# Kernel tuning notes

Hardware: AMD Instinct MI355X
Metric: run time of the kernel (lower is better)

The kernel has to match this reference:

```python
"""Two-layer hybrid decoder trunk (causal), forward over all positions.

Layer 0 (even): one combined q/k/v projection over 16 heads of width 64; heads 0-7 run
  stick-breaking attention (no positional encoding, strictly causal), heads 8-15 run
  MoBA block-sparse attention (rotary q/k, 256-key blocks, top-3 past blocks + own block).
  Head outputs are concatenated and mapped by one output projection.
Layer 1 (odd): forgetting attention (FoX), 16 heads, data-dependent per-head forget gates
  taken from the same combined input projection; no rotary.
Every layer: x += mixer(rmsnorm(x)); x += memory cross-attention (4 heads) into rmsnorm(mem);
  x += gated MLP with causal depthwise width-3 convolution between up-projection and activation.
Final RMSNorm.

Inputs: x (BATCH, SEQ, D_MODEL) f32, mem (BATCH, 256, D_MODEL) f32, positions (BATCH, SEQ) int32,
  plus per-layer parameters. Output: (BATCH, SEQ, D_MODEL).
"""
import jax, jax.numpy as jnp
from jax import lax

D_MODEL = 1024
BATCH = 1
SEQ = 16384
DEPTH = 2

HEAD_DIM = 64
N_HEADS = D_MODEL // HEAD_DIM
N_SB_HEADS = N_HEADS // 2
N_FOX_HEADS = N_HEADS
Q_BLOCK = 128
MOBA_BLOCK = 256
MOBA_TOPK = 3
ROPE_THETA = 10000.0
MEM_LEN = 256
XA_HEADS = 4
XA_HEAD_DIM = 64
XA_DIM = XA_HEADS * XA_HEAD_DIM
D_FF = 2816
CONV_WIDTH = 3
RMS_EPS = 1e-6
NEG_INF = -1e9
N_EVEN = (DEPTH + 1) // 2
N_ODD = DEPTH // 2


def rmsnorm(x, g):
    xf = x.astype(jnp.float32)
    y = xf * lax.rsqrt(jnp.mean(xf * xf, axis=-1, keepdims=True) + RMS_EPS)
    return (y * g.astype(jnp.float32)).astype(x.dtype)


def rope(x, positions):
    half = HEAD_DIM // 2
    inv_freq = ROPE_THETA ** (-jnp.arange(half, dtype=jnp.float32) / half)
    ang = positions.astype(jnp.float32)[:, None, :, None] * inv_freq
    cos, sin = jnp.cos(ang), jnp.sin(ang)
    xf = x.astype(jnp.float32)
    x1, x2 = xf[..., :half], xf[..., half:]
    return jnp.concatenate([x1 * cos - x2 * sin, x2 * cos + x1 * sin], axis=-1).astype(x.dtype)


def to_chunks(a):
    B, H, S = a.shape[:3]
    a = a.reshape((B, H, S // Q_BLOCK, Q_BLOCK) + a.shape[3:])
    return jnp.moveaxis(a, 2, 0)


def from_chunks(o):
    n, B, H, qb, dh = o.shape
    return jnp.moveaxis(o, 0, 2).reshape(B, H, n * qb, dh)


def stick_breaking_attention(q, k, v):
    S, dh = q.shape[2], q.shape[3]
    scale = dh ** -0.5
    key_pos = jnp.arange(S)

    def block(args):
        qb, start = args
        z = jnp.einsum('bhtd,bhsd->bhts', qb, k).astype(jnp.float32) * scale
        qpos = start + jnp.arange(Q_BLOCK)
        past = key_pos[None, :] < qpos[:, None]
        log_beta = jax.nn.log_sigmoid(z)
        log_1mb = jnp.where(past, log_beta - z, 0.0)
        tail = lax.cumsum(log_1mb, axis=3, reverse=True) - log_1mb
        a = jnp.where(past, jnp.exp(log_beta + tail), 0.0)
        return jnp.einsum('bhts,bhsd->bhtd', a.astype(v.dtype), v)

    starts = jnp.arange(S // Q_BLOCK) * Q_BLOCK
    return from_chunks(lax.map(block, (to_chunks(q), starts)))


def moba_attention(q, k, v):
    B, H, S, dh = q.shape
    scale = dh ** -0.5
    nb = -(-S // MOBA_BLOCK)
    pad = nb * MOBA_BLOCK - S
    kb = jnp.pad(k, ((0, 0), (0, 0), (0, pad), (0, 0))).reshape(B, H, nb, MOBA_BLOCK, dh)
    vb = jnp.pad(v, ((0, 0), (0, 0), (0, pad), (0, 0))).reshape(B, H, nb, MOBA_BLOCK, dh)
    k_mean = jnp.mean(kb.astype(jnp.float32), axis=3)
    n_sel = min(MOBA_TOPK, nb)
    bi = jnp.arange(B)[:, None, None, None]
    hi = jnp.arange(H)[None, :, None, None]
    blk_ids = jnp.arange(nb)

    def block(args):
        qb, start = args
        own = start // MOBA_BLOCK
        qpos = start + jnp.arange(Q_BLOCK)
        gate = jnp.einsum('bhtd,bhnd->bhtn', qb.astype(jnp.float32), k_mean)
        gate = jnp.where(blk_ids < own, gate, NEG_INF)
        _, idx = lax.top_k(gate, n_sel)
        valid = jnp.arange(n_sel) < own
        kg = kb[bi, hi, idx]
        vg = vb[bi, hi, idx]
        s_sel = jnp.einsum('bhtd,bhtnkd->bhtnk', qb, kg).astype(jnp.float32) * scale
        s_sel = jnp.where(valid[:, None], s_sel, NEG_INF).reshape(B, H, Q_BLOCK, n_sel * MOBA_BLOCK)
        k_own = lax.dynamic_index_in_dim(kb, own, axis=2, keepdims=False)
        v_own = lax.dynamic_index_in_dim(vb, own, axis=2, keepdims=False)
        s_own = jnp.einsum('bhtd,bhkd->bhtk', qb, k_own).astype(jnp.float32) * scale
        own_pos = own * MOBA_BLOCK + jnp.arange(MOBA_BLOCK)
        s_own = jnp.where(own_pos[None, :] <= qpos[:, None], s_own, NEG_INF)
        p = jax.nn.softmax(jnp.concatenate([s_sel, s_own], axis=-1), axis=-1).astype(v.dtype)
        p_sel = p[..., :n_sel * MOBA_BLOCK].reshape(B, H, Q_BLOCK, n_sel, MOBA_BLOCK)
        p_own = p[..., n_sel * MOBA_BLOCK:]
        return (jnp.einsum('bhtnk,bhtnkd->bhtd', p_sel, vg)
                + jnp.einsum('bhtk,bhkd->bhtd', p_own, v_own))

    starts = jnp.arange(S // Q_BLOCK) * Q_BLOCK
    return from_chunks(lax.map(block, (to_chunks(q), starts)))


def forgetting_attention(q, k, v, log_f):
    S, dh = q.shape[2], q.shape[3]
    scale = dh ** -0.5
    key_pos = jnp.arange(S)
    c = lax.cumsum(log_f, axis=2)

    def block(args):
        qb, cb, start = args
        qpos = start + jnp.arange(Q_BLOCK)
        s = (jnp.einsum('bhtd,bhsd->bhts', qb, k).astype(jnp.float32) * scale
             + cb[..., None] - c[:, :, None, :])
        s = jnp.where(key_pos[None, :] <= qpos[:, None], s, NEG_INF)
        p = jax.nn.softmax(s, axis=-1).astype(v.dtype)
        return jnp.einsum('bhts,bhsd->bhtd', p, v)

    starts = jnp.arange(S // Q_BLOCK) * Q_BLOCK
    return from_chunks(lax.map(block, (to_chunks(q), to_chunks(c), starts)))


def split_heads(a, n_heads):
    B, S, _ = a.shape
    return a.reshape(B, S, n_heads, HEAD_DIM).transpose(0, 2, 1, 3)


def merge_heads(o):
    B, H, S, dh = o.shape
    return o.transpose(0, 2, 1, 3).reshape(B, S, H * dh)


def sb_moba_mixer(h, positions, w_in, w_out):
    qkv = h @ w_in
    q = split_heads(qkv[..., :D_MODEL], N_HEADS)
    k = split_heads(qkv[..., D_MODEL:2 * D_MODEL], N_HEADS)
    v = split_heads(qkv[..., 2 * D_MODEL:], N_HEADS)
    o_sb = stick_breaking_attention(q[:, :N_SB_HEADS], k[:, :N_SB_HEADS], v[:, :N_SB_HEADS])
    o_moba = moba_attention(rope(q[:, N_SB_HEADS:], positions),
                            rope(k[:, N_SB_HEADS:], positions), v[:, N_SB_HEADS:])
    return merge_heads(jnp.concatenate([o_sb, o_moba], axis=1)) @ w_out


def fox_mixer(h, w_in, b_f, w_out):
    proj = h @ w_in
    q = split_heads(proj[..., :D_MODEL], N_FOX_HEADS)
    k = split_heads(proj[..., D_MODEL:2 * D_MODEL], N_FOX_HEADS)
    v = split_heads(proj[..., 2 * D_MODEL:3 * D_MODEL], N_FOX_HEADS)
    f_logit = (proj[..., 3 * D_MODEL:] + b_f).astype(jnp.float32)
    log_f = jax.nn.log_sigmoid(f_logit).transpose(0, 2, 1)
    return merge_heads(forgetting_attention(q, k, v, log_f)) @ w_out


def memory_cross_attention(h, mem_h, w_q, w_kv, w_out):
    B, S, _ = h.shape
    M = mem_h.shape[1]
    q = (h @ w_q).reshape(B, S, XA_HEADS, XA_HEAD_DIM)
    kv = (mem_h @ w_kv).reshape(B, M, 2, XA_HEADS, XA_HEAD_DIM)
    k, v = kv[:, :, 0], kv[:, :, 1]
    s = jnp.einsum('bshd,bmhd->bhsm', q, k).astype(jnp.float32) * (XA_HEAD_DIM ** -0.5)
    p = jax.nn.softmax(s, axis=-1).astype(h.dtype)
    o = jnp.einsum('bhsm,bmhd->bshd', p, v).reshape(B, S, XA_DIM)
    return o @ w_out


def conv_ffn(h, w_up, conv_w, conv_b, w_down):
    S = h.shape[1]
    u = h @ w_up
    up = jnp.pad(u, ((0, 0), (CONV_WIDTH - 1, 0), (0, 0)))
    c = conv_b
    for i in range(CONV_WIDTH):
        c = c + up[:, i:i + S] * conv_w[i]
    gate, val = c[..., :D_FF], c[..., D_FF:]
    return (jax.nn.silu(gate) * val) @ w_down


def setup_inputs(seed: int = 0) -> dict:
    key = jax.random.key(seed)
    ks = jax.random.split(key, 24)
    nrm = lambda k, shape, s: jax.random.normal(k, shape, jnp.float32) * s
    D = D_MODEL
    positions = jnp.broadcast_to(jnp.arange(SEQ, dtype=jnp.int32)[None, :], (BATCH, SEQ))
    fox_b_f = (jnp.broadcast_to(jnp.linspace(1.0, 4.0, N_FOX_HEADS, dtype=jnp.float32), (N_ODD, N_FOX_HEADS))
               + nrm(ks[9], (N_ODD, N_FOX_HEADS), 0.1))
    return {
        "x": nrm(ks[0], (BATCH, SEQ, D), 1.0),
        "mem": nrm(ks[1], (BATCH, MEM_LEN, D), 1.0),
        "positions": positions,
        "norm_mix_g": 1.0 + nrm(ks[2], (DEPTH, D), 0.02),
        "norm_xa_g": 1.0 + nrm(ks[3], (DEPTH, D), 0.02),
        "norm_mem_g": 1.0 + nrm(ks[4], (DEPTH, D), 0.02),
        "norm_ffn_g": 1.0 + nrm(ks[5], (DEPTH, D), 0.02),
        "ab_w_in": nrm(ks[6], (N_EVEN, D, 3 * D), D ** -0.5),
        "ab_w_out": nrm(ks[7], (N_EVEN, D, D), D ** -0.5),
        "fox_w_in": nrm(ks[8], (N_ODD, D, 3 * D + N_FOX_HEADS), D ** -0.5),
        "fox_b_f": fox_b_f,
        "fox_w_out": nrm(ks[10], (N_ODD, D, D), D ** -0.5),
        "xa_w_q": nrm(ks[11], (DEPTH, D, XA_DIM), D ** -0.5),
        "xa_w_kv": nrm(ks[12], (DEPTH, D, 2 * XA_DIM), D ** -0.5),
        "xa_w_out": nrm(ks[13], (DEPTH, XA_DIM, D), XA_DIM ** -0.5),
        "ffn_w_up": nrm(ks[14], (DEPTH, D, 2 * D_FF), D ** -0.5),
        "ffn_conv_w": nrm(ks[15], (DEPTH, CONV_WIDTH, 2 * D_FF), CONV_WIDTH ** -0.5),
        "ffn_conv_b": nrm(ks[16], (DEPTH, 2 * D_FF), 0.02),
        "ffn_w_down": nrm(ks[17], (DEPTH, D_FF, D), D_FF ** -0.5),
        "final_norm_g": 1.0 + nrm(ks[18], (D,), 0.02),
    }


def reference(x, mem, positions, norm_mix_g, norm_xa_g, norm_mem_g, norm_ffn_g,
              ab_w_in, ab_w_out, fox_w_in, fox_b_f, fox_w_out,
              xa_w_q, xa_w_kv, xa_w_out, ffn_w_up, ffn_conv_w, ffn_conv_b, ffn_w_down,
              final_norm_g):
    h = x
    for layer in range(DEPTH):
        n = layer // 2
        hn = rmsnorm(h, norm_mix_g[layer])
        if layer % 2 == 0:
            h = h + sb_moba_mixer(hn, positions, ab_w_in[n], ab_w_out[n])
        else:
            h = h + fox_mixer(hn, fox_w_in[n], fox_b_f[n], fox_w_out[n])
        h = h + memory_cross_attention(rmsnorm(h, norm_xa_g[layer]), rmsnorm(mem, norm_mem_g[layer]),
                                       xa_w_q[layer], xa_w_kv[layer], xa_w_out[layer])
        h = h + conv_ffn(rmsnorm(h, norm_ffn_g[layer]), ffn_w_up[layer], ffn_conv_w[layer],
                         ffn_conv_b[layer], ffn_w_down[layer])
    return rmsnorm(h, final_norm_g)
```

## Files before the change

kernel.hip:

```cpp
#include <hip/hip_runtime.h>
#include <hip/hip_cooperative_groups.h>
#include <cstdio>
#include <cstdint>
namespace cg = cooperative_groups;
namespace pg8 {
#define PG8_LAS __attribute__((address_space(3)))
typedef unsigned short bf16_t;
typedef short bf16x8 __attribute__((ext_vector_type(8)));
typedef float f32x4 __attribute__((ext_vector_type(4)));
typedef unsigned u32x4 __attribute__((ext_vector_type(4)));
constexpr int BM = 256, BK = 64, HALF = 128, HTB = HALF * BK * 2  , STAGE_BYTES = 8 * HTB, NXCD = 8, WGM = 8;

__host__ __device__ __forceinline__ int lds_byte(int r, int c) { const int st = (r >> 4) * 2 + (c >> 5), rr = r & 15, cc = c & 31, ob = rr * 64 + cc * 2; return st * 1024 + (ob ^ (((ob >> 9) & 1) << 5)); }
__host__ __device__ __forceinline__ void stage_rc(int b, int& R, int& C) { const int st = b / 1024, sb = b % 1024, swz = sb ^ (((sb >> 9) & 1) << 5); R = (st >> 1) * 16 + swz / 64; C = (st & 1) * 32 + (swz % 64) / 2; }
__host__ __device__ __forceinline__ int perm32(int rho) { const int n = rho >> 4, i = rho & 15; return 8 * (i >> 2) + 4 * n + (i & 3); }

struct Unit { int pm, pn; };
struct Gemm { const bf16_t* A; const bf16_t* Bt; int M, N, K; int a_w1, a_h, a_t; };

struct StaticOrder {
    int nM, nN, nwg, G, c;
    __host__ __device__ void init(int M, int N, int G_, int c_) { nM = M / BM; nN = N / BM; nwg = nM * nN; G = G_; c = c_; }
    __host__ __device__ bool next(int i, Unit& u) const {
        const long L = (long)i * G + c; if (L >= nwg) return false;
// ... 346 lines not shown
        LAS unsigned short* vt_ = (LAS unsigned short*)(bb_ + KB_BYTES + (8 * wid) * VT_STRIDE + lane * 2); \
        vt_[0 * 72] = (unsigned short)(vreg.x & 0xffffu); vt_[1 * 72] = (unsigned short)(vreg.x >> 16); vt_[2 * 72] = (unsigned short)(vreg.y & 0xffffu); vt_[3 * 72] = (unsigned short)(vreg.y >> 16); \
        vt_[4 * 72] = (unsigned short)(vreg.z & 0xffffu); vt_[5 * 72] = (unsigned short)(vreg.z >> 16); vt_[6 * 72] = (unsigned short)(vreg.w & 0xffffu); vt_[7 * 72] = (unsigned short)(vreg.w >> 16); \
        if (MODE == M_FOX) { if (tid < 64) ((LAS float*)(bb_ + KB_BYTES + VT_BYTES))[tid] = creg; } } while (0)
    LOADT(0, k1, v1, c1); if (NT > 1) LOADT(1, k2, v2, c2); if (NT > 2) LOADT(2, k3, v3, c3);
    STORET(0, k1, v1, c1);
    __syncthreads();
    const int kperm = (r32 & ~15) | (r32 & 3) | ((r32 & 4) << 1) | ((r32 & 8) >> 1);
    bool prev_active = false; int prevbuf = 0; bf16x8 pkP0 = (bf16x8){0, 0, 0, 0, 0, 0, 0, 0}, pkP1 = pkP0, pkP2 = pkP0, pkP3 = pkP0;
    for (int i0 = 0; i0 < NT; i0 += 3) {
        { const int i = i0 + 0; if (i >= NT) break;
        const int key0 = KEY0(i);
        if (i + 3 < NT) LOADT(i + 3, k1, v1, c1);
        LAS unsigned char* buf = lds + 0 * BUF_BYTES;
        bool active;
        if (MODE == M_XA) active = true;
        else if (MODE == M_MOBA) active = (i < 4) ? (key0 <= w0 + 31) : (((wmask >> ((i - 4) >> 2)) & 1ull) != 0ull);
        else active = key0 <= w0 + 31;
        if (active) {
            f32x16 p0, p1;
#pragma unroll
            for (int r = 0; r < 16; ++r) { p0[r] = 0.f; p1[r] = 0.f; }
            LAS unsigned char* kb = buf + kperm * 16 + hi * 1024;
            bf16x8 kf[8];
            if (MODE != M_FOX) {
#pragma unroll
            for (int d0 = 0; d0 < 4; ++d0) {
                const bf16x8 kf0 = *(const LAS bf16x8*)(kb + d0 * 2048), kf1 = *(const LAS bf16x8*)(kb + d0 * 2048 + 512);
                p0 = __builtin_amdgcn_mfma_f32_32x32x16_bf16(kf0, qr[d0], p0, 0, 0, 0);
                p1 = __builtin_amdgcn_mfma_f32_32x32x16_bf16(kf1, qr[d0], p1, 0, 0, 0);
            }
            } else {
#pragma unroll
                for (int d0 = 0; d0 < 4; ++d0) { kf[2 * d0] = *(const LAS bf16x8*)(kb + d0 * 2048); kf[2 * d0 + 1] = *(const LAS bf16x8*)(kb + d0 * 2048 + 512); }
                __builtin_amdgcn_sched_barrier(0);
            }
        if (prev_active) {
            const LAS unsigned char* vb = lds + prevbuf + KB_BYTES + r32 * VT_STRIDE + hi * 16;
#define PVS(s, pk) do { const bf16x8 a0_ = *(const LAS bf16x8*)(vb + (s) * 32), a1_ = *(const LAS bf16x8*)(vb + 32 * VT_STRIDE + (s) * 32); \
            o0 = __builtin_amdgcn_mfma_f32_32x32x16_bf16(a0_, pk, o0, 0, 0, 0); o1 = __builtin_amdgcn_mfma_f32_32x32x16_bf16(a1_, pk, o1, 0, 0, 0); } while (0)
            PVS(0, pkP0); PVS(1, pkP1); PVS(2, pkP2); PVS(3, pkP3);
#undef PVS
        }
            if (MODE == M_FOX) {
                __builtin_amdgcn_sched_barrier(0);
#pragma unroll
                for (int d0 = 0; d0 < 4; ++d0) {
                    p0 = __builtin_amdgcn_mfma_f32_32x32x16_bf16(kf[2 * d0], qr[d0], p0, 0, 0, 0);
                    p1 = __builtin_amdgcn_mfma_f32_32x32x16_bf16(kf[2 * d0 + 1], qr[d0], p1, 0, 0, 0);
                }
            }
            const int kl = key0 + 8 * hi;
            if (MODE == M_SB) {
                const bool nm = key0 + 63 >= w0;
                f32x16 L0, L1; float gt[4];
#pragma unroll
                for (int g = 0; g < 4; ++g) gt[g] = 0.f;
#pragma unroll
                for (int r = 0; r < 16; ++r) {
                    { const float z2 = p0[r] * C2; p0[r] = z2; float l1 = -(fmaxf(z2, 0.f) + __builtin_amdgcn_logf(1.0f + __builtin_amdgcn_exp2f(-fabsf(z2))));
                      if (nm && !(kl + 16 * (r >> 3) + (r & 7) < row)) l1 = 0.f; L0[r] = l1; gt[r >> 3] += l1; }
                    { const float z2 = p1[r] * C2; p1[r] = z2; float l1 = -(fmaxf(z2, 0.f) + __builtin_amdgcn_logf(1.0f + __builtin_amdgcn_exp2f(-fabsf(z2))));
                      if (nm && !(kl + 32 + 16 * (r >> 3) + (r & 7) < row)) l1 = 0.f; L1[r] = l1; gt[2 + (r >> 3)] += l1; }
                }
                float pt[4], after[4]; float run = 0.f;
#pragma unroll
                for (int g = 0; g < 4; ++g) pt[g] = __shfl_xor(gt[g], 32);
#pragma unroll
                for (int g = 3; g >= 0; --g) { after[g] = run + (hi ? 0.f : pt[g]); run += gt[g] + pt[g]; }
#pragma unroll
                for (int g8 = 1; g8 >= 0; --g8) {
                    float s0 = T + after[g8], s1 = T + after[2 + g8];
#pragma unroll
                    for (int e = 7; e >= 0; --e) { const int r = 8 * g8 + e;
// ... 39 lines not shown
                        }
                        corr = 1.0f; l_run += (sa.x + sa.y) + (sb.x + sb.y);
                    } else {
                    float mx = -INFINITY;
#pragma unroll
                    for (int r = 0; r < 16; ++r) mx = fmaxf(mx, fmaxf(p0[r], p1[r]));
                    mx *= C2;
                    if (MODE == M_MOBA) mx = rowsel ? mx : -INFINITY;
                    mx = fmaxf(mx, __shfl_xor(mx, 32));
                    const float m_new = fmaxf(m_run, mx); corr = __builtin_amdgcn_exp2f(m_run - m_new); m_run = m_new;
                    const float off = (MODE == M_MOBA && !rowsel) ? -INFINITY : -m_new;
                    float s0 = 0.f, s1 = 0.f;
#pragma unroll
                    for (int r = 0; r < 16; ++r) { const float e0 = __builtin_amdgcn_exp2f(fmaf(p0[r], C2, off)), e1 = __builtin_amdgcn_exp2f(fmaf(p1[r], C2, off)); s0 += e0; s1 += e1; p0[r] = e0; p1[r] = e1; }
                    l_run = l_run * corr + (s0 + s1);
                    }
                }
                if (__any(corr != 1.0f)) {
#pragma unroll
                    for (int r = 0; r < 16; ++r) { o0[r] *= corr; o1[r] *= corr; }
                }
            }
            pkP0 = pack8(p0, 0); pkP1 = pack8(p0, 8); pkP2 = pack8(p1, 0); pkP3 = pack8(p1, 8);
            if (MODE == M_FOX) asm volatile("" :: "v"(kf[0]), "v"(kf[1]), "v"(kf[2]), "v"(kf[3]), "v"(kf[4]), "v"(kf[5]), "v"(kf[6]), "v"(kf[7]));
        } else {
        if (prev_active) {
            const LAS unsigned char* vb = lds + prevbuf + KB_BYTES + r32 * VT_STRIDE + hi * 16;
#define PVS(s, pk) do { const bf16x8 a0_ = *(const LAS bf16x8*)(vb + (s) * 32), a1_ = *(const LAS bf16x8*)(vb + 32 * VT_STRIDE + (s) * 32); \
            o0 = __builtin_amdgcn_mfma_f32_32x32x16_bf16(a0_, pk, o0, 0, 0, 0); o1 = __builtin_amdgcn_mfma_f32_32x32x16_bf16(a1_, pk, o1, 0, 0, 0); } while (0)
            PVS(0, pkP0); PVS(1, pkP1); PVS(2, pkP2); PVS(3, pkP3);
#undef PVS
        }
        }
        prev_active = active; prevbuf = 0 * BUF_BYTES;
        if (i + 1 < NT) STORET(1, k2, v2, c2);
        if (MODE == M_SB || MODE == M_FOX) {
            bool vote;
            if (MODE == M_SB) vote = __all(T < -151.0f) != 0;
            else { const float cn = (key0 > 0) ? A.cf[key0 - 1] * LOG2E : 0.f; vote = __all(qb2 + cq2 - cn < m_run - 151.0f) != 0; }
            if (lane == 0) ((LAS unsigned*)(lds + VOTE_OFF))[(i & 1) * 8 + wid] = (active && vote) ? 1u : 0u;
        }
        __syncthreads();
        if (MODE == M_SB || MODE == M_FOX) {
            const LAS unsigned* vv = (const LAS unsigned*)(lds + VOTE_OFF) + (i & 1) * 8;
            const unsigned all8 = (vv[0] & vv[1]) & (vv[2] & vv[3]) & (vv[4] & vv[5]) & (vv[6] & vv[7]);
            if (all8) break;
        }
        }
        { const int i = i0 + 1; if (i >= NT) break;
        const int key0 = KEY0(i);
        if (i + 3 < NT) LOADT(i + 3, k2, v2, c2);
        LAS unsigned char* buf = lds + 1 * BUF_BYTES;
        bool active;
        if (MODE == M_XA) active = true;
        else if (MODE == M_MOBA) active = (i < 4) ? (key0 <= w0 + 31) : (((wmask >> ((i - 4) >> 2)) & 1ull) != 0ull);
        else active = key0 <= w0 + 31;
        if (active) {
            f32x16 p0, p1;
#pragma unroll
            for (int r = 0; r < 16; ++r) { p0[r] = 0.f; p1[r] = 0.f; }
            LAS unsigned char* kb = buf + kperm * 16 + hi * 1024;
            bf16x8 kf[8];
            if (MODE != M_FOX) {
#pragma unroll
            for (int d0 = 0; d0 < 4; ++d0) {
                const bf16x8 kf0 = *(const LAS bf16x8*)(kb + d0 * 2048), kf1 = *(const LAS bf16x8*)(kb + d0 * 2048 + 512);
                p0 = __builtin_amdgcn_mfma_f32_32x32x16_bf16(kf0, qr[d0], p0, 0, 0, 0);
                p1 = __builtin_amdgcn_mfma_f32_32x32x16_bf16(kf1, qr[d0], p1, 0, 0, 0);
            }
            } else {
#pragma unroll
                for (int d0 = 0; d0 < 4; ++d0) { kf[2 * d0] = *(const LAS bf16x8*)(kb + d0 * 2048); kf[2 * d0 + 1] = *(const LAS bf16x8*)(kb + d0 * 2048 + 512); }
                __builtin_amdgcn_sched_barrier(0);
            }
        if (prev_active) {
            const LAS unsigned char* vb = lds + prevbuf + KB_BYTES + r32 * VT_STRIDE + hi * 16;
#define PVS(s, pk) do { const bf16x8 a0_ = *(const LAS bf16x8*)(vb + (s) * 32), a1_ = *(const LAS bf16x8*)(vb + 32 * VT_STRIDE + (s) * 32); \
            o0 = __builtin_amdgcn_mfma_f32_32x32x16_bf16(a0_, pk, o0, 0, 0, 0); o1 = __builtin_amdgcn_mfma_f32_32x32x16_bf16(a1_, pk, o1, 0, 0, 0); } while (0)
            PVS(0, pkP0); PVS(1, pkP1); PVS(2, pkP2); PVS(3, pkP3);
#undef PVS
        }
            if (MODE == M_FOX) {
                __builtin_amdgcn_sched_barrier(0);
#pragma unroll
                for (int d0 = 0; d0 < 4; ++d0) {
                    p0 = __builtin_amdgcn_mfma_f32_32x32x16_bf16(kf[2 * d0], qr[d0], p0, 0, 0, 0);
                    p1 = __builtin_amdgcn_mfma_f32_32x32x16_bf16(kf[2 * d0 + 1], qr[d0], p1, 0, 0, 0);
                }
            }
            const int kl = key0 + 8 * hi;
            if (MODE == M_SB) {
                const bool nm = key0 + 63 >= w0;
                f32x16 L0, L1; float gt[4];
#pragma unroll
                for (int g = 0; g < 4; ++g) gt[g] = 0.f;
#pragma unroll
                for (int r = 0; r < 16; ++r) {
                    { const float z2 = p0[r] * C2; p0[r] = z2; float l1 = -(fmaxf(z2, 0.f) + __builtin_amdgcn_logf(1.0f + __builtin_amdgcn_exp2f(-fabsf(z2))));
                      if (nm && !(kl + 16 * (r >> 3) + (r & 7) < row)) l1 = 0.f; L0[r] = l1; gt[r >> 3] += l1; }
                    { const float z2 = p1[r] * C2; p1[r] = z2; float l1 = -(fmaxf(z2, 0.f) + __builtin_amdgcn_logf(1.0f + __builtin_amdgcn_exp2f(-fabsf(z2))));
                      if (nm && !(kl + 32 + 16 * (r >> 3) + (r & 7) < row)) l1 = 0.f; L1[r] = l1; gt[2 + (r >> 3)] += l1; }
                }
                float pt[4], after[4]; float run = 0.f;
#pragma unroll
                for (int g = 0; g < 4; ++g) pt[g] = __shfl_xor(gt[g], 32);
#pragma unroll
                for (int g = 3; g >= 0; --g) { after[g] = run + (hi ? 0.f : pt[g]); run += gt[g] + pt[g]; }
#pragma unroll
                for (int g8 = 1; g8 >= 0; --g8) {
                    float s0 = T + after[g8], s1 = T + after[2 + g8];
#pragma unroll
                    for (int e = 7; e >= 0; --e) { const int r = 8 * g8 + e;
// ... 39 lines not shown
                        }
                        corr = 1.0f; l_run += (sa.x + sa.y) + (sb.x + sb.y);
                    } else {
                    float mx = -INFINITY;
#pragma unroll
                    for (int r = 0; r < 16; ++r) mx = fmaxf(mx, fmaxf(p0[r], p1[r]));
                    mx *= C2;
                    if (MODE == M_MOBA) mx = rowsel ? mx : -INFINITY;
                    mx = fmaxf(mx, __shfl_xor(mx, 32));
                    const float m_new = fmaxf(m_run, mx); corr = __builtin_amdgcn_exp2f(m_run - m_new); m_run = m_new;
                    const float off = (MODE == M_MOBA && !rowsel) ? -INFINITY : -m_new;
                    float s0 = 0.f, s1 = 0.f;
#pragma unroll
                    for (int r = 0; r < 16; ++r) { const float e0 = __builtin_amdgcn_exp2f(fmaf(p0[r], C2, off)), e1 = __builtin_amdgcn_exp2f(fmaf(p1[r], C2, off)); s0 += e0; s1 += e1; p0[r] = e0; p1[r] = e1; }
                    l_run = l_run * corr + (s0 + s1);
                    }
                }
                if (__any(corr != 1.0f)) {
#pragma unroll
                    for (int r = 0; r < 16; ++r) { o0[r] *= corr; o1[r] *= corr; }
                }
            }
            pkP0 = pack8(p0, 0); pkP1 = pack8(p0, 8); pkP2 = pack8(p1, 0); pkP3 = pack8(p1, 8);
            if (MODE == M_FOX) asm volatile("" :: "v"(kf[0]), "v"(kf[1]), "v"(kf[2]), "v"(kf[3]), "v"(kf[4]), "v"(kf[5]), "v"(kf[6]), "v"(kf[7]));
        } else {
        if (prev_active) {
            const LAS unsigned char* vb = lds + prevbuf + KB_BYTES + r32 * VT_STRIDE + hi * 16;
#define PVS(s, pk) do { const bf16x8 a0_ = *(const LAS bf16x8*)(vb + (s) * 32), a1_ = *(const LAS bf16x8*)(vb + 32 * VT_STRIDE + (s) * 32); \
            o0 = __builtin_amdgcn_mfma_f32_32x32x16_bf16(a0_, pk, o0, 0, 0, 0); o1 = __builtin_amdgcn_mfma_f32_32x32x16_bf16(a1_, pk, o1, 0, 0, 0); } while (0)
            PVS(0, pkP0); PVS(1, pkP1); PVS(2, pkP2); PVS(3, pkP3);
#undef PVS
        }
        }
        prev_active = active; prevbuf = 1 * BUF_BYTES;
        if (i + 1 < NT) STORET(2, k3, v3, c3);
        if (MODE == M_SB || MODE == M_FOX) {
            bool vote;
            if (MODE == M_SB) vote = __all(T < -151.0f) != 0;
            else { const float cn = (key0 > 0) ? A.cf[key0 - 1] * LOG2E : 0.f; vote = __all(qb2 + cq2 - cn < m_run - 151.0f) != 0; }
            if (lane == 0) ((LAS unsigned*)(lds + VOTE_OFF))[(i & 1) * 8 + wid] = (active && vote) ? 1u : 0u;
        }
        __syncthreads();
        if (MODE == M_SB || MODE == M_FOX) {
            const LAS unsigned* vv = (const LAS unsigned*)(lds + VOTE_OFF) + (i & 1) * 8;
            const unsigned all8 = (vv[0] & vv[1]) & (vv[2] & vv[3]) & (vv[4] & vv[5]) & (vv[6] & vv[7]);
            if (all8) break;
        }
        }
        { const int i = i0 + 2; if (i >= NT) break;
        const int key0 = KEY0(i);
        if (i + 3 < NT) LOADT(i + 3, k3, v3, c3);
        LAS unsigned char* buf = lds + 2 * BUF_BYTES;
        bool active;
        if (MODE == M_XA) active = true;
        else if (MODE == M_MOBA) active = (i < 4) ? (key0 <= w0 + 31) : (((wmask >> ((i - 4) >> 2)) & 1ull) != 0ull);
        else active = key0 <= w0 + 31;
        if (active) {
            f32x16 p0, p1;
#pragma unroll
            for (int r = 0; r < 16; ++r) { p0[r] = 0.f; p1[r] = 0.f; }
            LAS unsigned char* kb = buf + kperm * 16 + hi * 1024;
            bf16x8 kf[8];
            if (MODE != M_FOX) {
#pragma unroll
            for (int d0 = 0; d0 < 4; ++d0) {
                const bf16x8 kf0 = *(const LAS bf16x8*)(kb + d0 * 2048), kf1 = *(const LAS bf16x8*)(kb + d0 * 2048 + 512);
                p0 = __builtin_amdgcn_mfma_f32_32x32x16_bf16(kf0, qr[d0], p0, 0, 0, 0);
                p1 = __builtin_amdgcn_mfma_f32_32x32x16_bf16(kf1, qr[d0], p1, 0, 0, 0);
            }
            } else {
#pragma unroll
                for (int d0 = 0; d0 < 4; ++d0) { kf[2 * d0] = *(const LAS bf16x8*)(kb + d0 * 2048); kf[2 * d0 + 1] = *(const LAS bf16x8*)(kb + d0 * 2048 + 512); }
                __builtin_amdgcn_sched_barrier(0);
            }
        if (prev_active) {
            const LAS unsigned char* vb = lds + prevbuf + KB_BYTES + r32 * VT_STRIDE + hi * 16;
#define PVS(s, pk) do { const bf16x8 a0_ = *(const LAS bf16x8*)(vb + (s) * 32), a1_ = *(const LAS bf16x8*)(vb + 32 * VT_STRIDE + (s) * 32); \
            o0 = __builtin_amdgcn_mfma_f32_32x32x16_bf16(a0_, pk, o0, 0, 0, 0); o1 = __builtin_amdgcn_mfma_f32_32x32x16_bf16(a1_, pk, o1, 0, 0, 0); } while (0)
            PVS(0, pkP0); PVS(1, pkP1); PVS(2, pkP2); PVS(3, pkP3);
#undef PVS
        }
            if (MODE == M_FOX) {
                __builtin_amdgcn_sched_barrier(0);
#pragma unroll
                for (int d0 = 0; d0 < 4; ++d0) {
                    p0 = __builtin_amdgcn_mfma_f32_32x32x16_bf16(kf[2 * d0], qr[d0], p0, 0, 0, 0);
                    p1 = __builtin_amdgcn_mfma_f32_32x32x16_bf16(kf[2 * d0 + 1], qr[d0], p1, 0, 0, 0);
                }
            }
            const int kl = key0 + 8 * hi;
            if (MODE == M_SB) {
                const bool nm = key0 + 63 >= w0;
                f32x16 L0, L1; float gt[4];
#pragma unroll
                for (int g = 0; g < 4; ++g) gt[g] = 0.f;
#pragma unroll
                for (int r = 0; r < 16; ++r) {
                    { const float z2 = p0[r] * C2; p0[r] = z2; float l1 = -(fmaxf(z2, 0.f) + __builtin_amdgcn_logf(1.0f + __builtin_amdgcn_exp2f(-fabsf(z2))));
                      if (nm && !(kl + 16 * (r >> 3) + (r & 7) < row)) l1 = 0.f; L0[r] = l1; gt[r >> 3] += l1; }
                    { const float z2 = p1[r] * C2; p1[r] = z2; float l1 = -(fmaxf(z2, 0.f) + __builtin_amdgcn_logf(1.0f + __builtin_amdgcn_exp2f(-fabsf(z2))));
                      if (nm && !(kl + 32 + 16 * (r >> 3) + (r & 7) < row)) l1 = 0.f; L1[r] = l1; gt[2 + (r >> 3)] += l1; }
                }
                float pt[4], after[4]; float run = 0.f;
#pragma unroll
                for (int g = 0; g < 4; ++g) pt[g] = __shfl_xor(gt[g], 32);
#pragma unroll
                for (int g = 3; g >= 0; --g) { after[g] = run + (hi ? 0.f : pt[g]); run += gt[g] + pt[g]; }
#pragma unroll
                for (int g8 = 1; g8 >= 0; --g8) {
                    float s0 = T + after[g8], s1 = T + after[2 + g8];
#pragma unroll
                    for (int e = 7; e >= 0; --e) { const int r = 8 * g8 + e;
// ... 39 lines not shown
                        }
                        corr = 1.0f; l_run += (sa.x + sa.y) + (sb.x + sb.y);
                    } else {
                    float mx = -INFINITY;
#pragma unroll
                    for (int r = 0; r < 16; ++r) mx = fmaxf(mx, fmaxf(p0[r], p1[r]));
                    mx *= C2;
                    if (MODE == M_MOBA) mx = rowsel ? mx : -INFINITY;
                    mx = fmaxf(mx, __shfl_xor(mx, 32));
                    const float m_new = fmaxf(m_run, mx); corr = __builtin_amdgcn_exp2f(m_run - m_new); m_run = m_new;
                    const float off = (MODE == M_MOBA && !rowsel) ? -INFINITY : -m_new;
                    float s0 = 0.f, s1 = 0.f;
#pragma unroll
                    for (int r = 0; r < 16; ++r) { const float e0 = __builtin_amdgcn_exp2f(fmaf(p0[r], C2, off)), e1 = __builtin_amdgcn_exp2f(fmaf(p1[r], C2, off)); s0 += e0; s1 += e1; p0[r] = e0; p1[r] = e1; }
                    l_run = l_run * corr + (s0 + s1);
                    }
                }
                if (__any(corr != 1.0f)) {
#pragma unroll
                    for (int r = 0; r < 16; ++r) { o0[r] *= corr; o1[r] *= corr; }
                }
            }
            pkP0 = pack8(p0, 0); pkP1 = pack8(p0, 8); pkP2 = pack8(p1, 0); pkP3 = pack8(p1, 8);
            if (MODE == M_FOX) asm volatile("" :: "v"(kf[0]), "v"(kf[1]), "v"(kf[2]), "v"(kf[3]), "v"(kf[4]), "v"(kf[5]), "v"(kf[6]), "v"(kf[7]));
        } else {
        if (prev_active) {
            const LAS unsigned char* vb = lds + prevbuf + KB_BYTES + r32 * VT_STRIDE + hi * 16;
#define PVS(s, pk) do { const bf16x8 a0_ = *(const LAS bf16x8*)(vb + (s) * 32), a1_ = *(const LAS bf16x8*)(vb + 32 * VT_STRIDE + (s) * 32); \
            o0 = __builtin_amdgcn_mfma_f32_32x32x16_bf16(a0_, pk, o0, 0, 0, 0); o1 = __builtin_amdgcn_mfma_f32_32x32x16_bf16(a1_, pk, o1, 0, 0, 0); } while (0)
            PVS(0, pkP0); PVS(1, pkP1); PVS(2, pkP2); PVS(3, pkP3);
#undef PVS
        }
        }
        prev_active = active; prevbuf = 2 * BUF_BYTES;
        if (i + 1 < NT) STORET(0, k1, v1, c1);
        if (MODE == M_SB || MODE == M_FOX) {
            bool vote;
            if (MODE == M_SB) vote = __all(T < -151.0f) != 0;
            else { const float cn = (key0 > 0) ? A.cf[key0 - 1] * LOG2E : 0.f; vote = __all(qb2 + cq2 - cn < m_run - 151.0f) != 0; }
            if (lane == 0) ((LAS unsigned*)(lds + VOTE_OFF))[(i & 1) * 8 + wid] = (active && vote) ? 1u : 0u;
        }
        __syncthreads();
        if (MODE == M_SB || MODE == M_FOX) {
            const LAS unsigned* vv = (const LAS unsigned*)(lds + VOTE_OFF) + (i & 1) * 8;
            const unsigned all8 = (vv[0] & vv[1]) & (vv[2] & vv[3]) & (vv[4] & vv[5]) & (vv[6] & vv[7]);
            if (all8) break;
        }
// ... 300 lines not shown
}

typedef const __attribute__((address_space(4))) char* kargp_t;
__device__ __forceinline__ const void* kin(int i) { size_t o = (size_t)i * 8; asm volatile("" : "+s"(o)); return *(const void* const __attribute__((address_space(4)))*)((kargp_t)__builtin_amdgcn_kernarg_segment_ptr() + o); }
__device__ __forceinline__ unsigned char* wsoff(size_t off) { unsigned char* w = (unsigned char*)kin(21); asm volatile("" : "+s"(off)); return w + off; }
#define INF(i) ((const float*)kin(i))
#define OUTP ((float*)kin(20))
#define WSP(T, off) ((T*)wsoff(off))

#define GSYNC() do { XcdBarrier b_; b_.bar = WSP(unsigned, WS_BAR); b_.x = xb_xcc_id(); b_.st = (volatile LAS unsigned*)(lds + 147456 - 64); xcd_barrier(b_); } while (0)
__global__ void __launch_bounds__(512, 2) fwd_kernel(Args args) {
    extern __shared__ __attribute__((aligned(16))) unsigned char lds_raw[];
    LAS unsigned char* lds = (LAS unsigned char*)lds_raw;
    cg::grid_group grid = cg::this_grid();
    (void)args;
    if (threadIdx.x == 0) { volatile LAS unsigned* st_ = (volatile LAS unsigned*)(lds + 147456 - 64); st_[0] = 0u; st_[1] = 0u; }
#pragma unroll 1
    for (int rep_ = 0; rep_ < REP_PRO; ++rep_) {
        int tid_ = threadIdx.x; asm volatile("" : "+v"(tid_)); const int tid = tid_, lane = tid & 63, wave = __builtin_amdgcn_readfirstlane(tid >> 6);
        const int G = (int)gridDim.x, gw = (int)blockIdx.x * 8 + wave, NGW = G * 8, gt = (int)blockIdx.x * 512 + tid, NGT = G * 512;
        LAS float* scr = (LAS float*)(lds + wave * 16384); int rot = 0;
        conv_weight(INF(7), 3072, 1024, 3072, 3072, 1, INF(3), WSP(bf16_t, WS_WIN0), scr, gw, NGW, lane, rot);
        conv_weight(INF(8), 1024, 1024, 1024, 1024, 0, nullptr, WSP(bf16_t, WS_WOUT0), scr, gw, NGW, lane, rot);
        conv_weight(INF(9), 3088, 1024, 3072, 3072, 0, INF(3) + 1024, WSP(bf16_t, WS_WIN1), scr, gw, NGW, lane, rot);
        { const float* wi = INF(9); const float* gm = INF(3) + 1024; bf16_t* wf = WSP(bf16_t, WS_WFT);
          for (int idx = gt; idx < 32 * 1024; idx += NGT) { const int n = idx >> 10, k = idx & 1023; wf[idx] = (bf16_t)f2bf(n < 16 ? gm[k] * wi[(size_t)k * 3088 + 3072 + n] : 0.f); } }
        conv_weight(INF(11), 1024, 1024, 1024, 1024, 0, nullptr, WSP(bf16_t, WS_WOUT1), scr, gw, NGW, lane, rot);
#pragma unroll 1
        for (int l = 0; l < 2; ++l) {
            conv_weight(INF(12) + (size_t)l * 1024 * 256, 256, 1024, 256, 256, 0, INF(4) + l * 1024, WSP(bf16_t, WS_WXQ) + (size_t)l * 256 * 1024, scr, gw, NGW, lane, rot);
            conv_weight(INF(13) + (size_t)l * 1024 * 512, 512, 1024, 512, 512, 0, nullptr, WSP(bf16_t, WS_WXKV) + (size_t)l * 512 * 1024, scr, gw, NGW, lane, rot);
            conv_weight(INF(14) + (size_t)l * 256 * 1024, 1024, 256, 1024, 1024, 0, nullptr, WSP(bf16_t, WS_WXO) + (size_t)l * 1024 * 256, scr, gw, NGW, lane, rot);
            conv_weight(INF(15) + (size_t)l * 1024 * NUP, NUP, 1024, NUP, NUP, 2, INF(6) + l * 1024, WSP(bf16_t, WS_WUP) + (size_t)l * NUP * 1024, scr, gw, NGW, lane, rot);
            conv_weight(INF(18) + (size_t)l * DFF * 1024, 1024, DFF, 1024, 1024, 0, nullptr, WSP(bf16_t, WS_WDN) + (size_t)l * 1024 * DFF, scr, gw, NGW, lane, rot);
        }
        {
            const float* x = INF(0); float* ssq = WSP(float, WS_SSQ); bf16_t* XB = WSP(bf16_t, WS_XB);
            for (int m = gw; m < S; m += NGW) {
                const f32x4* xr = (const f32x4*)(x + (size_t)m * D) + lane; f32x4 v[4]; float s = 0.f;
#pragma unroll
                for (int j = 0; j < 4; ++j) { v[j] = xr[64 * j]; s += (v[j][0] * v[j][0] + v[j][1] * v[j][1]) + (v[j][2] * v[j][2] + v[j][3] * v[j][3]); }
                s = wave_sum(s); if (lane == 0) ssq[m] = s;
                unsigned long long* o8 = (unsigned long long*)(XB + (size_t)m * D) + lane;
#pragma unroll
                for (int j = 0; j < 4; ++j) o8[64 * j] = (unsigned long long)pk2(v[j][0], v[j][1]) | ((unsigned long long)pk2(v[j][2], v[j][3]) << 32);
            }
            for (int idx = gt; idx < 6 * S; idx += NGT) ssq[S + idx] = 0.f;
            for (int idx = gt; idx < 2 * D / 2; idx += NGT) ((unsigned*)(XB - 2 * D))[idx] = 0u;
            for (int idx = gt; idx < 256 * D / 2; idx += NGT) ((unsigned*)(XB + (size_t)S * D))[idx] = 0u;
            if (gt < 32) WSP(unsigned, WS_KMX)[gt] = 0u;
            if (gt < 128) WSP(unsigned, WS_CNT)[gt] = 0u;
            for (int idx = gt; idx < XCD_BAR_WORDS; idx += NGT) WSP(unsigned, WS_BAR)[idx] = 0u;
        }
        {
            const float* mem = INF(1); const float* g_mem = INF(5); bf16_t* MN = WSP(bf16_t, WS_MN);
            for (int m = gw; m < MEM; m += NGW) {
                const f32x4* xr = (const f32x4*)(mem + (size_t)m * D) + lane; f32x4 v[4]; float s = 0.f;
#pragma unroll
// ... 130 lines not shown
                    for (int k = 0; k < 8; ++k) before += sc[k];
                    for (int k = 0; k < wv; ++k) before += sc[8 + k];
                    const double excl = before + (incl - (a + b));
                    float* dst = WSP(float, WS_CF) + (size_t)h * S + e0;
                    dst[0] = (float)(excl + a); dst[1] = (float)(excl + a + b);
                    __syncthreads();
                }
            }
            GSYNC();
#pragma unroll 1
            for (int rep_ = 0; rep_ < REP_FOX; ++rep_)
            attn_units<att::M_FOX>(lds, WSP(unsigned, WS_CNT) + 64, 0, 1024, 16, 0, true, WSP(bf16_t, WS_Q), 1024, WSP(bf16_t, WS_K), WSP(bf16_t, WS_V), 1024, WSP(bf16_t, WS_O), 1024, WSP(float, WS_CF), WSP(unsigned, WS_KMX), nullptr);
        }
        GSYNC();
#pragma unroll 1
        for (int rep_ = REP_OUT - 1; rep_ >= 0; --rep_)
        { pg8::EpiRes E{(layer == 0 && rep_ == 0) ? INF(0) : (const float*)OUTP, OUTP, WSP(bf16_t, WS_XB), rep_ ? WSP(float, WS_DUMMY) : WSP(float, WS_SSQ) + (size_t)(3 * layer + 1) * S, rep_ ? 0.0f : (layer == 0 ? SC_MIX0 : SC_MIX1)};
          run_gemm(lds, WSP(bf16_t, WS_O), layer == 0 ? WSP(bf16_t, WS_WOUT0) : WSP(bf16_t, WS_WOUT1), S / 256, 1024, 1024, 64, 128, 256, E); }
        GSYNC();
#pragma unroll 1
        for (int rep_ = 0; rep_ < REP_XQ; ++rep_)
        { pg8::EpiBf E{WSP(bf16_t, WS_XQ), 256, WSP(float, WS_SSQ) + (size_t)(3 * layer + 1) * S, 0, 0, nullptr, nullptr, nullptr};
          run_gemm(lds, WSP(bf16_t, WS_XB), WSP(bf16_t, WS_WXQ) + (size_t)layer * 256 * 1024, S / 256, 256, 1024, 64, 128, 256, E); }
        if (layer == 0 && (int)blockIdx.x >= 64 && (int)blockIdx.x < 68) {
            const int l = ((int)blockIdx.x - 64) >> 1;
            pg8::EpiBf E2{WSP(bf16_t, WS_MKV) + (size_t)l * MEM * 512, 512, nullptr, 0, 0, nullptr, nullptr, nullptr};
            run_gemm(lds, WSP(bf16_t, WS_MN) + (size_t)l * MEM * D, WSP(bf16_t, WS_WXKV) + (size_t)l * 512 * 1024, 1, 512, 1024, 64, 128, 256, E2, 64 + 2 * l);
        }
        GSYNC();
#pragma unroll 1
        for (int rep_ = 0; rep_ < REP_XA; ++rep_)
        attn_units<att::M_XA>(lds, nullptr, 0, 256, 4, 0, false, WSP(bf16_t, WS_XQ), 256, WSP(bf16_t, WS_MKV) + (size_t)layer * MEM * 512, WSP(bf16_t, WS_MKV) + (size_t)layer * MEM * 512 + 256, 512, WSP(bf16_t, WS_XO), 256, nullptr, nullptr, nullptr);
        GSYNC();
#pragma unroll 1
        for (int rep_ = REP_XO - 1; rep_ >= 0; --rep_)
        { pg8::EpiRes E{OUTP, OUTP, WSP(bf16_t, WS_XB), rep_ ? WSP(float, WS_DUMMY) : WSP(float, WS_SSQ) + (size_t)(3 * layer + 2) * S, rep_ ? 0.0f : SC_XA};
          run_gemm(lds, WSP(bf16_t, WS_XO), WSP(bf16_t, WS_WXO) + (size_t)layer * 1024 * 256, S / 256, 1024, 256, 64, 128, 256, E); }
        GSYNC();
#pragma unroll 1
        for (int rep_ = 0; rep_ < REP_UP; ++rep_)
        { pg8::EpiUpConv E{WSP(bf16_t, WS_ACT), WSP(float, WS_SSQ) + (size_t)(3 * layer + 2) * S, INF(16) + (size_t)layer * 3 * NUP, INF(17) + (size_t)layer * NUP};
          run_gemm(lds, WSP(bf16_t, WS_XB) - 2 * D, WSP(bf16_t, WS_WUP) + (size_t)layer * NUP * 1024, 66, NUP, 1024, 126, 64, 252, E); }
        GSYNC();
#pragma unroll 1
        for (int rep_ = REP_DN - 1; rep_ >= 0; --rep_)
        { pg8::EpiRes E{OUTP, OUTP, layer == 1 ? (bf16_t*)nullptr : WSP(bf16_t, WS_XB), rep_ ? WSP(float, WS_DUMMY) : WSP(float, WS_SSQ) + (size_t)(3 * layer + 3) * S, rep_ ? 0.0f : SC_FFN};
// ... 40 lines not shown
```

Before: 1.767 ms.

## Defer layer-1 weight conversion into idle blocks during layer-0 XQ phase

Layer-1 weight conversions (fox input/output, forget-gate weights, XA q/out, FFN up/down) move out of the prologue. They now run on blocks 68 and above, which are idle while the small layer-0 cross-attention query GEMM and mem-KV projection execute. This shortens the serial prologue by overlapping weight preparation with layer-0 work. The change also drops the FoX-specific split of K-fragment loads and QK MFMAs around the PV step, so FoX uses the same interleaved load/MFMA path as the other modes. That may change register pressure and scheduling for the FoX attention loop.

New measurement: 1.733 ms. No clear change (-1.9%).

```diff
diff --git a/kernel.hip b/kernel.hip
--- a/kernel.hip
+++ b/kernel.hip
@@ -392,18 +392,11 @@
 #pragma unroll
             for (int r = 0; r < 16; ++r) { p0[r] = 0.f; p1[r] = 0.f; }
             LAS unsigned char* kb = buf + kperm * 16 + hi * 1024;
-            bf16x8 kf[8];
-            if (MODE != M_FOX) {
 #pragma unroll
             for (int d0 = 0; d0 < 4; ++d0) {
                 const bf16x8 kf0 = *(const LAS bf16x8*)(kb + d0 * 2048), kf1 = *(const LAS bf16x8*)(kb + d0 * 2048 + 512);
                 p0 = __builtin_amdgcn_mfma_f32_32x32x16_bf16(kf0, qr[d0], p0, 0, 0, 0);
                 p1 = __builtin_amdgcn_mfma_f32_32x32x16_bf16(kf1, qr[d0], p1, 0, 0, 0);
-            }
-            } else {
-#pragma unroll
-                for (int d0 = 0; d0 < 4; ++d0) { kf[2 * d0] = *(const LAS bf16x8*)(kb + d0 * 2048); kf[2 * d0 + 1] = *(const LAS bf16x8*)(kb + d0 * 2048 + 512); }
-                __builtin_amdgcn_sched_barrier(0);
             }
         if (prev_active) {
             const LAS unsigned char* vb = lds + prevbuf + KB_BYTES + r32 * VT_STRIDE + hi * 16;
@@ -412,14 +405,6 @@
             PVS(0, pkP0); PVS(1, pkP1); PVS(2, pkP2); PVS(3, pkP3);
 #undef PVS
         }
-            if (MODE == M_FOX) {
-                __builtin_amdgcn_sched_barrier(0);
-#pragma unroll
-                for (int d0 = 0; d0 < 4; ++d0) {
-                    p0 = __builtin_amdgcn_mfma_f32_32x32x16_bf16(kf[2 * d0], qr[d0], p0, 0, 0, 0);
-                    p1 = __builtin_amdgcn_mfma_f32_32x32x16_bf16(kf[2 * d0 + 1], qr[d0], p1, 0, 0, 0);
-                }
-            }
             const int kl = key0 + 8 * hi;
             if (MODE == M_SB) {
                 const bool nm = key0 + 63 >= w0;
@@ -505,7 +490,6 @@
                 }
             }
             pkP0 = pack8(p0, 0); pkP1 = pack8(p0, 8); pkP2 = pack8(p1, 0); pkP3 = pack8(p1, 8);
-            if (MODE == M_FOX) asm volatile("" :: "v"(kf[0]), "v"(kf[1]), "v"(kf[2]), "v"(kf[3]), "v"(kf[4]), "v"(kf[5]), "v"(kf[6]), "v"(kf[7]));
         } else {
         if (prev_active) {
             const LAS unsigned char* vb = lds + prevbuf + KB_BYTES + r32 * VT_STRIDE + hi * 16;
@@ -543,18 +527,11 @@
 #pragma unroll
             for (int r = 0; r < 16; ++r) { p0[r] = 0.f; p1[r] = 0.f; }
             LAS unsigned char* kb = buf + kperm * 16 + hi * 1024;
-            bf16x8 kf[8];
-            if (MODE != M_FOX) {
 #pragma unroll
             for (int d0 = 0; d0 < 4; ++d0) {
                 const bf16x8 kf0 = *(const LAS bf16x8*)(kb + d0 * 2048), kf1 = *(const LAS bf16x8*)(kb + d0 * 2048 + 512);
                 p0 = __builtin_amdgcn_mfma_f32_32x32x16_bf16(kf0, qr[d0], p0, 0, 0, 0);
                 p1 = __builtin_amdgcn_mfma_f32_32x32x16_bf16(kf1, qr[d0], p1, 0, 0, 0);
-            }
-            } else {
-#pragma unroll
-                for (int d0 = 0; d0 < 4; ++d0) { kf[2 * d0] = *(const LAS bf16x8*)(kb + d0 * 2048); kf[2 * d0 + 1] = *(const LAS bf16x8*)(kb + d0 * 2048 + 512); }
-                __builtin_amdgcn_sched_barrier(0);
             }
         if (prev_active) {
             const LAS unsigned char* vb = lds + prevbuf + KB_BYTES + r32 * VT_STRIDE + hi * 16;
@@ -563,14 +540,6 @@
             PVS(0, pkP0); PVS(1, pkP1); PVS(2, pkP2); PVS(3, pkP3);
 #undef PVS
         }
-            if (MODE == M_FOX) {
-                __builtin_amdgcn_sched_barrier(0);
-#pragma unroll
-                for (int d0 = 0; d0 < 4; ++d0) {
-                    p0 = __builtin_amdgcn_mfma_f32_32x32x16_bf16(kf[2 * d0], qr[d0], p0, 0, 0, 0);
-                    p1 = __builtin_amdgcn_mfma_f32_32x32x16_bf16(kf[2 * d0 + 1], qr[d0], p1, 0, 0, 0);
-                }
-            }
             const int kl = key0 + 8 * hi;
             if (MODE == M_SB) {
                 const bool nm = key0 + 63 >= w0;
@@ -656,7 +625,6 @@
                 }
             }
             pkP0 = pack8(p0, 0); pkP1 = pack8(p0, 8); pkP2 = pack8(p1, 0); pkP3 = pack8(p1, 8);
-            if (MODE == M_FOX) asm volatile("" :: "v"(kf[0]), "v"(kf[1]), "v"(kf[2]), "v"(kf[3]), "v"(kf[4]), "v"(kf[5]), "v"(kf[6]), "v"(kf[7]));
         } else {
         if (prev_active) {
             const LAS unsigned char* vb = lds + prevbuf + KB_BYTES + r32 * VT_STRIDE + hi * 16;
@@ -694,18 +662,11 @@
 #pragma unroll
             for (int r = 0; r < 16; ++r) { p0[r] = 0.f; p1[r] = 0.f; }
             LAS unsigned char* kb = buf + kperm * 16 + hi * 1024;
-            bf16x8 kf[8];
-            if (MODE != M_FOX) {
 #pragma unroll
             for (int d0 = 0; d0 < 4; ++d0) {
                 const bf16x8 kf0 = *(const LAS bf16x8*)(kb + d0 * 2048), kf1 = *(const LAS bf16x8*)(kb + d0 * 2048 + 512);
                 p0 = __builtin_amdgcn_mfma_f32_32x32x16_bf16(kf0, qr[d0], p0, 0, 0, 0);
                 p1 = __builtin_amdgcn_mfma_f32_32x32x16_bf16(kf1, qr[d0], p1, 0, 0, 0);
-            }
-            } else {
-#pragma unroll
-                for (int d0 = 0; d0 < 4; ++d0) { kf[2 * d0] = *(const LAS bf16x8*)(kb + d0 * 2048); kf[2 * d0 + 1] = *(const LAS bf16x8*)(kb + d0 * 2048 + 512); }
-                __builtin_amdgcn_sched_barrier(0);
             }
         if (prev_active) {
             const LAS unsigned char* vb = lds + prevbuf + KB_BYTES + r32 * VT_STRIDE + hi * 16;
@@ -714,14 +675,6 @@
             PVS(0, pkP0); PVS(1, pkP1); PVS(2, pkP2); PVS(3, pkP3);
 #undef PVS
         }
-            if (MODE == M_FOX) {
-                __builtin_amdgcn_sched_barrier(0);
-#pragma unroll
-                for (int d0 = 0; d0 < 4; ++d0) {
-                    p0 = __builtin_amdgcn_mfma_f32_32x32x16_bf16(kf[2 * d0], qr[d0], p0, 0, 0, 0);
-                    p1 = __builtin_amdgcn_mfma_f32_32x32x16_bf16(kf[2 * d0 + 1], qr[d0], p1, 0, 0, 0);
-                }
-            }
             const int kl = key0 + 8 * hi;
             if (MODE == M_SB) {
                 const bool nm = key0 + 63 >= w0;
@@ -807,7 +760,6 @@
                 }
             }
             pkP0 = pack8(p0, 0); pkP1 = pack8(p0, 8); pkP2 = pack8(p1, 0); pkP3 = pack8(p1, 8);
-            if (MODE == M_FOX) asm volatile("" :: "v"(kf[0]), "v"(kf[1]), "v"(kf[2]), "v"(kf[3]), "v"(kf[4]), "v"(kf[5]), "v"(kf[6]), "v"(kf[7]));
         } else {
         if (prev_active) {
             const LAS unsigned char* vb = lds + prevbuf + KB_BYTES + r32 * VT_STRIDE + hi * 16;
@@ -1154,18 +1106,12 @@
         LAS float* scr = (LAS float*)(lds + wave * 16384); int rot = 0;
         conv_weight(INF(7), 3072, 1024, 3072, 3072, 1, INF(3), WSP(bf16_t, WS_WIN0), scr, gw, NGW, lane, rot);
         conv_weight(INF(8), 1024, 1024, 1024, 1024, 0, nullptr, WSP(bf16_t, WS_WOUT0), scr, gw, NGW, lane, rot);
-        conv_weight(INF(9), 3088, 1024, 3072, 3072, 0, INF(3) + 1024, WSP(bf16_t, WS_WIN1), scr, gw, NGW, lane, rot);
-        { const float* wi = INF(9); const float* gm = INF(3) + 1024; bf16_t* wf = WSP(bf16_t, WS_WFT);
-          for (int idx = gt; idx < 32 * 1024; idx += NGT) { const int n = idx >> 10, k = idx & 1023; wf[idx] = (bf16_t)f2bf(n < 16 ? gm[k] * wi[(size_t)k * 3088 + 3072 + n] : 0.f); } }
-        conv_weight(INF(11), 1024, 1024, 1024, 1024, 0, nullptr, WSP(bf16_t, WS_WOUT1), scr, gw, NGW, lane, rot);
+        conv_weight(INF(12), 256, 1024, 256, 256, 0, INF(4), WSP(bf16_t, WS_WXQ), scr, gw, NGW, lane, rot);
 #pragma unroll 1
-        for (int l = 0; l < 2; ++l) {
-            conv_weight(INF(12) + (size_t)l * 1024 * 256, 256, 1024, 256, 256, 0, INF(4) + l * 1024, WSP(bf16_t, WS_WXQ) + (size_t)l * 256 * 1024, scr, gw, NGW, lane, rot);
-            conv_weight(INF(13) + (size_t)l * 1024 * 512, 512, 1024, 512, 512, 0, nullptr, WSP(bf16_t, WS_WXKV) + (size_t)l * 512 * 1024, scr, gw, NGW, lane, rot);
-            conv_weight(INF(14) + (size_t)l * 256 * 1024, 1024, 256, 1024, 1024, 0, nullptr, WSP(bf16_t, WS_WXO) + (size_t)l * 1024 * 256, scr, gw, NGW, lane, rot);
-            conv_weight(INF(15) + (size_t)l * 1024 * NUP, NUP, 1024, NUP, NUP, 2, INF(6) + l * 1024, WSP(bf16_t, WS_WUP) + (size_t)l * NUP * 1024, scr, gw, NGW, lane, rot);
-            conv_weight(INF(18) + (size_t)l * DFF * 1024, 1024, DFF, 1024, 1024, 0, nullptr, WSP(bf16_t, WS_WDN) + (size_t)l * 1024 * DFF, scr, gw, NGW, lane, rot);
-        }
+        for (int l = 0; l < 2; ++l) conv_weight(INF(13) + (size_t)l * 1024 * 512, 512, 1024, 512, 512, 0, nullptr, WSP(bf16_t, WS_WXKV) + (size_t)l * 512 * 1024, scr, gw, NGW, lane, rot);
+        conv_weight(INF(14), 1024, 256, 1024, 1024, 0, nullptr, WSP(bf16_t, WS_WXO), scr, gw, NGW, lane, rot);
+        conv_weight(INF(15), NUP, 1024, NUP, NUP, 2, INF(6), WSP(bf16_t, WS_WUP), scr, gw, NGW, lane, rot);
+        conv_weight(INF(18), 1024, DFF, 1024, 1024, 0, nullptr, WSP(bf16_t, WS_WDN), scr, gw, NGW, lane, rot);
         {
             const float* x = INF(0); float* ssq = WSP(float, WS_SSQ); bf16_t* XB = WSP(bf16_t, WS_XB);
             for (int m = gw; m < S; m += NGW) {
@@ -1342,6 +1288,19 @@
         for (int rep_ = 0; rep_ < REP_XQ; ++rep_)
         { pg8::EpiBf E{WSP(bf16_t, WS_XQ), 256, WSP(float, WS_SSQ) + (size_t)(3 * layer + 1) * S, 0, 0, nullptr, nullptr, nullptr};
           run_gemm(lds, WSP(bf16_t, WS_XB), WSP(bf16_t, WS_WXQ) + (size_t)layer * 256 * 1024, S / 256, 256, 1024, 64, 128, 256, E); }
+        if (layer == 0 && (int)blockIdx.x >= 68) {
+            int tid_ = threadIdx.x; asm volatile("" : "+v"(tid_)); const int tid = tid_, lane = tid & 63, wave = __builtin_amdgcn_readfirstlane(tid >> 6);
+            const int gw = ((int)blockIdx.x - 68) * 8 + wave, NGW = ((int)gridDim.x - 68) * 8, gt = ((int)blockIdx.x - 68) * 512 + tid, NGT = ((int)gridDim.x - 68) * 512;
+            LAS float* scr = (LAS float*)(lds + wave * 16384); int rot = 0;
+            conv_weight(INF(9), 3088, 1024, 3072, 3072, 0, INF(3) + 1024, WSP(bf16_t, WS_WIN1), scr, gw, NGW, lane, rot);
+            { const float* wi = INF(9); const float* gm = INF(3) + 1024; bf16_t* wf = WSP(bf16_t, WS_WFT);
+              for (int idx = gt; idx < 32 * 1024; idx += NGT) { const int n = idx >> 10, k = idx & 1023; wf[idx] = (bf16_t)f2bf(n < 16 ? gm[k] * wi[(size_t)k * 3088 + 3072 + n] : 0.f); } }
+            conv_weight(INF(11), 1024, 1024, 1024, 1024, 0, nullptr, WSP(bf16_t, WS_WOUT1), scr, gw, NGW, lane, rot);
+            conv_weight(INF(12) + (size_t)1024 * 256, 256, 1024, 256, 256, 0, INF(4) + 1024, WSP(bf16_t, WS_WXQ) + (size_t)256 * 1024, scr, gw, NGW, lane, rot);
+            conv_weight(INF(14) + (size_t)256 * 1024, 1024, 256, 1024, 1024, 0, nullptr, WSP(bf16_t, WS_WXO) + (size_t)1024 * 256, scr, gw, NGW, lane, rot);
+            conv_weight(INF(15) + (size_t)1024 * NUP, NUP, 1024, NUP, NUP, 2, INF(6) + 1024, WSP(bf16_t, WS_WUP) + (size_t)NUP * 1024, scr, gw, NGW, lane, rot);
+            conv_weight(INF(18) + (size_t)DFF * 1024, 1024, DFF, 1024, 1024, 0, nullptr, WSP(bf16_t, WS_WDN) + (size_t)1024 * DFF, scr, gw, NGW, lane, rot);
+        }
         if (layer == 0 && (int)blockIdx.x >= 64 && (int)blockIdx.x < 68) {
             const int l = ((int)blockIdx.x - 64) >> 1;
             pg8::EpiBf E2{WSP(bf16_t, WS_MKV) + (size_t)l * MEM * 512, 512, nullptr, 0, 0, nullptr, nullptr, nullptr};
```
